# Optimization experiments

Hardware: AMD Instinct MI355X
Metric: run time of the kernel (lower is better)

## Reference

```python
import jax
import jax.numpy as jnp
from jax import lax

D_MODEL = 1024
BATCH = 2
SEQ = 16384
DEPTH = 4

CTX_LEN = 256
GRID_W = 64
HEAD_DIM = 64
GROUP_HEADS = 4
GROUP_W = GROUP_HEADS * HEAD_DIM
N_MIXERS = 4
MIX_W = N_MIXERS * GROUP_W
MLA_Q_RANK = 256
MLA_KV_RANK = 128
MLA_NOPE = 64
MLA_ROPE = 32
MLA_V = 64
MLA_BLOCK = 128
RET_CHUNK = 128
NA_KR = 8
NA_KC = 16
SWA_KV_HEADS = 2
SWA_WINDOW = 128
SWA_BLOCK = 128
FFN_HIDDEN = ((8 * D_MODEL + 3 * 256 - 1) // (3 * 256)) * 256
ROPE_THETA = 10000.0
EPS = 1e-6
NEG_INF = -1e30

IN_SIZES = (MLA_Q_RANK, MLA_KV_RANK, MLA_ROPE,
            GROUP_W, GROUP_W, GROUP_W, GROUP_W, GROUP_W,
            GROUP_W, GROUP_W, GROUP_W,
            GROUP_W, SWA_KV_HEADS * HEAD_DIM, SWA_KV_HEADS * HEAD_DIM)
IN_W = sum(IN_SIZES)
IN_SPLIT = tuple(sum(IN_SIZES[:i + 1]) for i in range(len(IN_SIZES) - 1))


def rms_norm(x, g):
    xf = x.astype(jnp.float32)
    y = xf * lax.rsqrt(jnp.mean(xf * xf, axis=-1, keepdims=True) + EPS)
    return (y * g.astype(jnp.float32)).astype(x.dtype)


def head_rms(t):
    return t * lax.rsqrt(jnp.mean(t * t, axis=-1, keepdims=True) + EPS)


def heads(t, h):
    b, n, _ = t.shape
    return t.reshape(b, n, h, -1).transpose(0, 2, 1, 3)


def merge_heads(t):
    b, h, n, d = t.shape
    return t.transpose(0, 2, 1, 3).reshape(b, n, h * d)


def rope_1d(x, pos):
    d = x.shape[-1]
    inv = ROPE_THETA ** (-jnp.arange(0, d, 2, dtype=jnp.float32) / d)
    ang = pos.astype(jnp.float32)[:, None] * inv[None, :]
    cos, sin = jnp.cos(ang), jnp.sin(ang)
    xf = x.astype(jnp.float32)
    x1, x2 = xf[..., : d // 2], xf[..., d // 2:]
    return jnp.concatenate([x1 * cos - x2 * sin, x2 * cos + x1 * sin], axis=-1).astype(x.dtype)


def rope_2d(x, row, col):
    h = x.shape[-1] // 2
    return jnp.concatenate([rope_1d(x[..., :h], row), rope_1d(x[..., h:], col)], axis=-1)


def softmax_attend(q, k, v, scale, sink=None):
    s = jnp.einsum('bhqd,bhkd->bhqk', q, k, preferred_element_type=jnp.float32) * scale
    if sink is not None:
        s = jnp.concatenate([s, jnp.broadcast_to(sink.astype(jnp.float32)[None, :, None, None], s.shape[:-1] + (1,))], axis=-1)
    p = jax.nn.softmax(s, axis=-1)
    if sink is not None:
        p = p[..., :-1]
    return jnp.einsum('bhqk,bhkd->bhqd', p.astype(v.dtype), v)


def mla_mixer(xcq, xckv, xkr, ycq, yckv, ykr, row, col, q_norm, w_uq, kv_norm, w_ukv):
    H = GROUP_HEADS
    scale = (MLA_NOPE + MLA_ROPE) ** -0.5

    def qkv(cq, ckv, kr, rotate):
        q = heads(rms_norm(cq, q_norm) @ w_uq, H)
        kv = heads(rms_norm(ckv, kv_norm) @ w_ukv, H)
        q_nope, q_rope = q[..., :MLA_NOPE], q[..., MLA_NOPE:]
        k_nope, v = kv[..., :MLA_NOPE], kv[..., MLA_NOPE:]
        k_rope = kr[:, None]
        if rotate:
            q_rope = rope_2d(q_rope, row, col)
            k_rope = rope_2d(k_rope, row, col)
        k_rope = jnp.broadcast_to(k_rope, k_nope.shape[:-1] + (MLA_ROPE,))
        return (jnp.concatenate([q_nope, q_rope], axis=-1),
                jnp.concatenate([k_nope, k_rope], axis=-1), v)

    qx, kx, vx = qkv(xcq, xckv, xkr, True)
    qy, ky, vy = qkv(ycq, yckv, ykr, False)
    k_all = jnp.concatenate([kx, ky], axis=2)
    v_all = jnp.concatenate([vx, vy], axis=2)
    B, _, S, dq = qx.shape
    nb = S // MLA_BLOCK
    qb = jnp.moveaxis(qx.reshape(B, H, nb, MLA_BLOCK, dq), 2, 0)
    ob = lax.map(lambda qblk: softmax_attend(qblk, k_all, v_all, scale), qb)
    ox = jnp.moveaxis(ob, 0, 2).reshape(B, H, S, MLA_V)
    oy = softmax_attend(qy, ky, vy, scale)
    return merge_heads(ox), merge_heads(oy)


def retention_scan(q, k, v, log_g, state0):
    B, H, T, _ = q.shape
    C = RET_CHUNK
    n = T // C
    i = jnp.arange(C, dtype=jnp.float32)
    diff = i[:, None] - i[None, :]
    lg = log_g[:, None, None]
    inner_decay = jnp.where(diff >= 0, jnp.exp(lg * jnp.maximum(diff, 0.0)), 0.0)
    q_decay = jnp.exp(lg * (i + 1.0)[:, None])
    k_decay = jnp.exp(lg * (C - 1.0 - i)[:, None])
    chunk_decay = jnp.exp(lg * C)

    def chunks(t):
        return jnp.moveaxis(t.reshape(B, H, n, C, t.shape[-1]), 2, 0)

    def step(state, inp):
        qc, kc, vc = inp
        att = jnp.einsum('bhid,bhjd->bhij', qc, kc) * inner_decay
        out = (jnp.einsum('bhij,bhjd->bhid', att, vc)
               + jnp.einsum('bhid,bhde->bhie', qc, state) * q_decay)
        state = state * chunk_decay + jnp.einsum('bhjd,bhje->bhde', kc * k_decay, vc)
        return state, out

    state, out = lax.scan(step, state0, (chunks(q), chunks(k), chunks(v)))
    return jnp.moveaxis(out, 0, 2).reshape(B, H, T, v.shape[-1]), state


def retention_mixer(xq, xk, xv, xgf, xgb, yq, yk, yv, ygf, ygb, decay, row, col):
    H = GROUP_HEADS
    f32 = jnp.float32
    kscale = HEAD_DIM ** -0.5
    q = rope_2d(heads(xq, H), row, col).astype(f32)
    k = rope_2d(heads(xk, H), row, col).astype(f32) * kscale
    v = heads(xv, H).astype(f32)
    qy = heads(yq, H).astype(f32)
    ky = heads(yk, H).astype(f32) * kscale
    vy = heads(yv, H).astype(f32)
    log_g = jax.nn.log_sigmoid(decay.astype(f32))
    zero = jnp.zeros((q.shape[0], H, HEAD_DIM, HEAD_DIM), f32)
    flip = lambda t: jnp.flip(t, axis=2)
    yf, sf = retention_scan(qy, ky, vy, log_g[0], zero)
    of, _ = retention_scan(q, k, v, log_g[0], sf)
    yb, sb = retention_scan(flip(qy), flip(ky), flip(vy), log_g[1], zero)
    ob, _ = retention_scan(flip(q), flip(k), flip(v), log_g[1], sb)

    def gate_merge(o_f, o_b, gf, gb):
        out = (head_rms(o_f) * jax.nn.silu(heads(gf, H).astype(f32))
               + head_rms(flip(o_b)) * jax.nn.silu(heads(gb, H).astype(f32)))
        return merge_heads(out).astype(gf.dtype)

    return gate_merge(of, ob, xgf, xgb), gate_merge(yf, yb, ygf, ygb)


def na_mixer(xq, xk, xv, yq, yk, yv, rpb):
    B, S, _ = xq.shape
    H, d = GROUP_HEADS, HEAD_DIM
    rows = S // GRID_W
    kr = min(NA_KR, rows)
    scale = d ** -0.5
    q = xq.reshape(B, rows, GRID_W, H, d)
    k = xk.reshape(B, rows, GRID_W, H, d)
    v = xv.reshape(B, rows, GRID_W, H, d)
    r = jnp.arange(rows)
    r0 = jnp.clip(r - kr // 2, 0, rows - kr)
    row_idx = r0[:, None] + jnp.arange(kr)[None, :]
    kg = k[:, row_idx]
    vg = v[:, row_idx]
    c = jnp.arange(GRID_W)
    c0 = jnp.clip(c - NA_KC // 2, 0, GRID_W - NA_KC)
    col_in = (c[None, :] >= c0[:, None]) & (c[None, :] < c0[:, None] + NA_KC)
    dr = row_idx - r[:, None] + NA_KR - 1
    dc = jnp.clip(c[None, :] - c[:, None], -(NA_KC - 1), NA_KC - 1) + NA_KC - 1
    bias = rpb[:, dr[:, None, :, None], dc[None, :, None, :]].astype(jnp.float32)
    s_loc = jnp.einsum('brchd,brkwhd->bhrckw', q, kg, preferred_element_type=jnp.float32) * scale + bias
    s_loc = jnp.where(col_in[:, None, :], s_loc, NEG_INF)
    kyh = yk.reshape(B, -1, H, d)
    vyh = yv.reshape(B, -1, H, d)
    s_ctx = jnp.einsum('brchd,blhd->bhrcl', q, kyh, preferred_element_type=jnp.float32) * scale
    n_loc = kr * GRID_W
    p = jax.nn.softmax(jnp.concatenate([s_loc.reshape(B, H, rows, GRID_W, n_loc), s_ctx], axis=-1), axis=-1)
    p_loc = p[..., :n_loc].reshape(B, H, rows, GRID_W, kr, GRID_W).astype(xv.dtype)
    p_ctx = p[..., n_loc:].astype(xv.dtype)
    ox = (jnp.einsum('bhrckw,brkwhd->brchd', p_loc, vg)
          + jnp.einsum('bhrcl,blhd->brchd', p_ctx, vyh)).reshape(B, S, H * d)
    oy = softmax_attend(heads(yq, H), heads(yk, H), heads(yv, H), scale)
    return ox, merge_heads(oy)


def swa_mixer(xq, xk, xv, yq, yk, yv, sink, row, col):
    B, S, _ = xq.shape
    Hq, Hk = GROUP_HEADS, SWA_KV_HEADS
    G = Hq // Hk
    d = HEAD_DIM
    Bl = SWA_BLOCK
    nb = S // Bl
    scale = d ** -0.5
    q = rope_2d(heads(xq, Hq), row, col)
    k = rope_2d(heads(xk, Hk), row, col)
    v = heads(xv, Hk)
    qb = q.reshape(B, Hk, G, nb, Bl, d)

    def window(t):
        tp = jnp.pad(t, ((0, 0), (0, 0), (Bl, Bl), (0, 0))).reshape(B, Hk, nb + 2, Bl, d)
        return jnp.concatenate([tp[:, :, :-2], tp[:, :, 1:-1], tp[:, :, 2:]], axis=3)

    kw, vw = window(k), window(v)
    qi = jnp.arange(Bl)
    j = jnp.arange(3 * Bl)
    blk = jnp.arange(nb)
    key_pos = (blk[:, None] - 1) * Bl + j[None, :]
    delta = j[None, :] - Bl - qi[:, None]
    valid = (jnp.abs(delta) <= SWA_WINDOW)[None] & ((key_pos >= 0) & (key_pos < S))[:, None, :]
    s_win = jnp.einsum('bkgnqd,bknjd->bkgnqj', qb, kw, preferred_element_type=jnp.float32) * scale
    s_win = jnp.where(valid, s_win, NEG_INF)
    ky = heads(yk, Hk)
    vy = heads(yv, Hk)
    L = ky.shape[2]
    s_ctx = jnp.einsum('bkgnqd,bkld->bkgnql', qb, ky, preferred_element_type=jnp.float32) * scale
    s_sink = jnp.broadcast_to(sink.astype(jnp.float32).reshape(Hk, G, 1, 1, 1), (B, Hk, G, nb, Bl, 1))
    p = jax.nn.softmax(jnp.concatenate([s_win, s_ctx, s_sink], axis=-1), axis=-1)
    ox = (jnp.einsum('bkgnqj,bknjd->bkgnqd', p[..., :3 * Bl].astype(xv.dtype), vw)
          + jnp.einsum('bkgnql,bkld->bkgnqd', p[..., 3 * Bl:3 * Bl + L].astype(xv.dtype), vy))
    ox = ox.reshape(B, Hq, S, d)
    oy = softmax_attend(heads(yq, Hq), jnp.repeat(ky, G, axis=1), jnp.repeat(vy, G, axis=1), scale, sink)
    return merge_heads(ox), merge_heads(oy)


def token_mixers(px, py, row, col, mla_q_norm, mla_w_uq, mla_kv_norm, mla_w_ukv, ret_decay, na_rpb, swa_sink):
    xs = jnp.split(px, IN_SPLIT, axis=-1)
    ys = jnp.split(py, IN_SPLIT, axis=-1)
    mla_x, mla_y = mla_mixer(xs[0], xs[1], xs[2], ys[0], ys[1], ys[2], row, col,
                             mla_q_norm, mla_w_uq, mla_kv_norm, mla_w_ukv)
    ret_x, ret_y = retention_mixer(xs[3], xs[4], xs[5], xs[6], xs[7],
                                   ys[3], ys[4], ys[5], ys[6], ys[7], ret_decay, row, col)
    na_x, na_y = na_mixer(xs[8], xs[9], xs[10], ys[8], ys[9], ys[10], na_rpb)
    swa_x, swa_y = swa_mixer(xs[11], xs[12], xs[13], ys[11], ys[12], ys[13], swa_sink, row, col)
    return (jnp.concatenate([mla_x, ret_x, na_x, swa_x], axis=-1),
            jnp.concatenate([mla_y, ret_y, na_y, swa_y], axis=-1))


def swiglu(h, w1, w3, w2):
    return (jax.nn.silu(h @ w1) * (h @ w3)) @ w2

# ... rest of the reference not shown
```

## Files before the change

### kernel.hip

```cpp
#include <hip/hip_runtime.h>
#include <hip/hip_cooperative_groups.h>
#include <cstdio>
#include <cstdint>
namespace cg = cooperative_groups;

#ifndef MULTI_LAUNCH
#define MULTI_LAUNCH 0
#endif

typedef unsigned short bf16_t;
typedef short bf16x8 __attribute__((ext_vector_type(8)));
typedef short s16x4 __attribute__((ext_vector_type(4)));
typedef float f32x4 __attribute__((ext_vector_type(4)));
typedef float f32x2 __attribute__((ext_vector_type(2)));
typedef __bf16 bf2_t __attribute__((ext_vector_type(2)));
typedef unsigned u32x4 __attribute__((ext_vector_type(4)));
typedef unsigned u32x2 __attribute__((ext_vector_type(2)));
#define MK4(a,b,c,d) ((u32x4){(a),(b),(c),(d)})
#define MK2(a,b) ((u32x2){(a),(b)})

#define NROWS 33280
#define NLAT 32768
#define PW 3072
#define LOG2E 1.4426950408889634f
// ... 155 lines not shown
      float inv = exp2f(-(float)(2 * i) / 16.f * 13.287712379549449f);
      float ang = (float)pos * inv;
      float n = rintf(ang * 0.15915494309189535f);
      float r = fmaf(-n, 6.28318548202514648f, ang); r = fmaf(-n, -1.74845553146951715e-07f, r);
      p.rope32[(pos * 8 + i) * 2] = cosf(r); p.rope32[(pos * 8 + i) * 2 + 1] = sinf(r);
    }
  }
}

__device__ void norm_phase(const Params& p, int l, int which, int bid, int nb) {
  const int wave = otid() >> 6, lane = otid() & 63;
  const float* g = (which == 0 ? p.norm1_g : p.norm2_g) + l * 1024;
  for (int row = bid * 4 + wave; row < NROWS; row += nb * 4) {
    const float* src = which == 0 ? xsrc(p, l, row) : xrow(p, row);
    const float* md = p.mod + (size_t)(l * 3 + modv(row)) * 6144 + which * 3072;
    f32x4 v[4]; float ss = 0.f;
#pragma unroll
    for (int i = 0; i < 4; ++i) { v[i] = *(const f32x4*)(src + i * 256 + lane * 4); ss += v[i][0] * v[i][0] + v[i][1] * v[i][1] + v[i][2] * v[i][2] + v[i][3] * v[i][3]; }
    ss = wave_sum(ss);
    float rinv = rsqrtf(ss * (1.f / 1024.f) + 1e-6f);
#pragma unroll
    for (int i = 0; i < 4; ++i) {
      int col = i * 256 + lane * 4;
      f32x4 g4 = *(const f32x4*)(g + col), sh = *(const f32x4*)(md + col), sc = *(const f32x4*)(md + 1024 + col);
      f32x4 y;
#pragma unroll
      for (int j = 0; j < 4; ++j) y[j] = (v[i][j] * rinv * g4[j]) * (1.f + sc[j]) + sh[j];
      *(u32x2*)(p.ACT + (size_t)row * 1024 + col) = MK2(pack2(y[0], y[1]), pack2(y[2], y[3]));
    }
  }
}

__device__ void final_norm_phase(const Params& p, int bid, int nb) {
  const int wave = otid() >> 6, lane = otid() & 63;
  for (int row = bid * 4 + wave; row < NLAT; row += nb * 4) {
    float* src = p.out + (size_t)row * 1024;
    f32x4 v[4]; float ss = 0.f;
#pragma unroll
    for (int i = 0; i < 4; ++i) { v[i] = *(const f32x4*)(src + i * 256 + lane * 4); ss += v[i][0] * v[i][0] + v[i][1] * v[i][1] + v[i][2] * v[i][2] + v[i][3] * v[i][3]; }
    ss = wave_sum(ss);
    float rinv = rsqrtf(ss * (1.f / 1024.f) + 1e-6f);
#pragma unroll
    for (int i = 0; i < 4; ++i) {
      int col = i * 256 + lane * 4;
      f32x4 g4 = *(const f32x4*)(p.final_g + col);
      f32x4 y;
#pragma unroll
      for (int j = 0; j < 4; ++j) y[j] = v[i][j] * rinv * g4[j];
      *(f32x4*)(src + col) = y;
    }
  }
}

#define GSTR 72
template <class Epi>
__device__ __forceinline__ void gemm_tile(const bf16_t* __restrict__ A, int lda, const bf16_t* __restrict__ Bt, int ldb, int K, int m0, int n0,
                                          const Epi& epi, char* lds) {
  bf16_t* As = (bf16_t*)lds;
  bf16_t* Bs = As + 2 * 128 * GSTR;
  const int tid = otid(), wave = tid >> 6, lane = tid & 63, wm = wave >> 1, wn = wave & 1, lr = lane & 15, quad = lane >> 4;
  const int lrow = tid >> 3, lch = tid & 7;
  rsrc_t gar = mkbuf(A + (size_t)m0 * lda), gbr = mkbuf(Bt + (size_t)n0 * ldb);
  unsigned aoff[4], boff[4];
#pragma unroll
  for (int i = 0; i < 4; ++i) { aoff[i] = (unsigned)((lrow + 32 * i) * lda + lch * 8) * 2u; boff[i] = (unsigned)((lrow + 32 * i) * ldb + lch * 8) * 2u; }
  u32x4 ra0[4], rb0[4], ra1[4], rb1[4];
  f32x4 acc[4][4];
#pragma unroll
  for (int i = 0; i < 4; ++i)
#pragma unroll
    for (int j = 0; j < 4; ++j) acc[i][j] = (f32x4){0.f, 0.f, 0.f, 0.f};
  const int nk = K >> 6;
#pragma unroll
  for (int i = 0; i < 4; ++i) { ra0[i] = bload16(gar, aoff[i], 0); rb0[i] = bload16(gbr, boff[i], 0); }
#pragma unroll
  for (int i = 0; i < 4; ++i) { ra1[i] = bload16(gar, aoff[i], 128u); rb1[i] = bload16(gbr, boff[i], 128u); }
  __syncthreads();
#pragma unroll
  for (int i = 0; i < 4; ++i) { *(u32x4*)(As + (lrow + 32 * i) * GSTR + lch * 8) = ra0[i]; *(u32x4*)(Bs + (lrow + 32 * i) * GSTR + lch * 8) = rb0[i]; }
  __syncthreads();
  const bf16_t* as0 = As + (wm * 64 + lr) * GSTR + quad * 8;
  const bf16_t* bs0 = Bs + (wn * 64 + lr) * GSTR + quad * 8;
#define GEMM_COMPUTE(BUF)                                                                                         \
  {                                                                                                               \
    const bf16_t* as = as0 + (BUF) * 128 * GSTR;                                                                  \
    const bf16_t* bs = bs0 + (BUF) * 128 * GSTR;                                                                  \
    _Pragma("unroll") for (int ks = 0; ks < 2; ++ks) {                                                            \
      bf16x8 af[4], bfr[4];                                                                                       \
      _Pragma("unroll") for (int i = 0; i < 4; ++i) {                                                             \
        af[i] = *(const bf16x8*)(as + i * 16 * GSTR + ks * 32);                                                   \
        bfr[i] = *(const bf16x8*)(bs + i * 16 * GSTR + ks * 32);                                                  \
      }                                                                                                           \
      _Pragma("unroll") for (int mi = 0; mi < 4; ++mi)                                                            \
        _Pragma("unroll") for (int ni = 0; ni < 4; ++ni) acc[mi][ni] = mfma16(bfr[ni], af[mi], acc[mi][ni]);      \
    }                                                                                                             \
  }
  for (int kt = 0; kt < nk; kt += 2) {
    if (kt + 2 < nk) {
      const unsigned so = (unsigned)(kt + 2) * 128u;
#pragma unroll
      for (int i = 0; i < 4; ++i) { ra0[i] = bload16(gar, aoff[i], so); rb0[i] = bload16(gbr, boff[i], so); }
    }
    GEMM_COMPUTE(0)
#pragma unroll
    for (int i = 0; i < 4; ++i) { *(u32x4*)(As + 128 * GSTR + (lrow + 32 * i) * GSTR + lch * 8) = ra1[i]; *(u32x4*)(Bs + 128 * GSTR + (lrow + 32 * i) * GSTR + lch * 8) = rb1[i]; }
    __syncthreads();
    if (kt + 3 < nk) {
      const unsigned so = (unsigned)(kt + 3) * 128u;
#pragma unroll
      for (int i = 0; i < 4; ++i) { ra1[i] = bload16(gar, aoff[i], so); rb1[i] = bload16(gbr, boff[i], so); }
    }
    GEMM_COMPUTE(1)
    if (kt + 2 < nk) {
#pragma unroll
      for (int i = 0; i < 4; ++i) { *(u32x4*)(As + (lrow + 32 * i) * GSTR + lch * 8) = ra0[i]; *(u32x4*)(Bs + (lrow + 32 * i) * GSTR + lch * 8) = rb0[i]; }
    }
    __syncthreads();
  }
#undef GEMM_COMPUTE
  epi(acc, m0 + wm * 64, n0 + wn * 64, lr, quad);
}

__device__ __forceinline__ void tile_coord(int t, int nN, int& pm, int& pn) {
  int gsz = 20 * nN; int g = t / gsz, r = t % gsz; pm = g * 20 + (r % 20); pn = r / 20;
}

struct EpiWin {
  bf16_t* P;
  __device__ __forceinline__ void operator()(f32x4 (&acc)[4][4], int mb, int nbs, int lr, int quad) const {
#pragma unroll
    for (int mi = 0; mi < 4; ++mi) {
      bf16_t* rp = P + (size_t)(mb + mi * 16 + lr) * PW + nbs + quad * 4;
#pragma unroll
      for (int ni = 0; ni < 4; ++ni) *(u32x2*)(rp + ni * 16) = MK2(pack2(acc[mi][ni][0], acc[mi][ni][1]), pack2(acc[mi][ni][2], acc[mi][ni][3]));
    }
  }
};

struct EpiResid {
  const Params* p; int l; int goff; int use_src;
  __device__ __forceinline__ void operator()(f32x4 (&acc)[4][4], int mb, int nbs, int lr, int quad) const {
#pragma unroll
    for (int mi = 0; mi < 4; ++mi) {
      int row = mb + mi * 16 + lr;
      const float* gate = p->mod + (size_t)(l * 3 + modv(row)) * 6144 + goff;
      const float* src = use_src ? xsrc(*p, l, row) : xrow(*p, row);
      float* dst = xrow(*p, row);
#pragma unroll
      for (int ni = 0; ni < 4; ++ni) {
        int col = nbs + ni * 16 + quad * 4;
        f32x4 g4 = *(const f32x4*)(gate + col), x4 = *(const f32x4*)(src + col);
#pragma unroll
        for (int j = 0; j < 4; ++j) x4[j] += g4[j] * acc[mi][ni][j];
        *(f32x4*)(dst + col) = x4;
      }
    }
  }
};

struct EpiFfn1 {
  bf16_t* U;
  __device__ __forceinline__ void operator()(f32x4 (&acc)[4][4], int mb, int nbs, int lr, int quad) const {
#pragma unroll
    for (int mi = 0; mi < 4; ++mi) {
      int row = mb + mi * 16 + lr;
#pragma unroll
      for (int pr = 0; pr < 2; ++pr) {
        int ucol = ((nbs + pr * 32) >> 5) * 16 + quad * 4;
        float u[4];
#pragma unroll
        for (int j = 0; j < 4; ++j) u[j] = silu_f(acc[mi][2 * pr][j]) * acc[mi][2 * pr + 1][j];
        *(u32x2*)(U + (size_t)row * 2816 + ucol) = MK2(pack2(u[0], u[1]), pack2(u[2], u[3]));
      }
    }
  }
};

struct EpiUq {
// ... 150 lines not shown
    }
  }
#pragma unroll
  for (int dir = 0; dir < 2; ++dir) {
    float* ks = p.Ksum + ((size_t)(dir * 260 + c) * 4 + h) * 4096;
#pragma unroll
    for (int dt = 0; dt < 4; ++dt)
#pragma unroll
      for (int j = 0; j < 4; ++j) ks[(wave * 16 + quad * 4 + j) * 64 + dt * 16 + lr] = acc[dir][dt][j];
  }
}

__device__ void swa_rope_item(const Params& p, int mt) {
  const int tid = otid();
  for (int idx = tid; idx < 128 * 24; idx += 256) {
    int r = idx / 24, pp = idx % 24;
    int row = mt * 128 + r, tok = row & 16383, prow = tok >> 6, pcol = tok & 63;
    int hd = pp >> 2, pr = pp & 3;
    bf16_t* base = p.P + (size_t)row * PW + (hd < 4 ? C_SQ + hd * 64 : C_SK + (hd - 4) * 64);
    float o1[8], o2[8]; int c0;
    rope64_pair_vals(base, pr, prow, pcol, p.rope64, true, o1, o2, c0);
    *(u32x4*)(base + c0 * 8) = pack8(o1); *(u32x4*)(base + (c0 + 2) * 8) = pack8(o2);
  }
}

__device__ void mla_krope_item(const Params& p, int m0, int h) {
  const int tid = otid();
  int row = m0 + (tid >> 1), part = tid & 1;
  bool latent = row < NLAT;
  int tok = row & 16383, pos = part == 0 ? (tok >> 6) : (tok & 63);
  const bf16_t* src = p.P + (size_t)row * PW + C_KR + part * 16;
  u32x4 a = *(const u32x4*)src, b = *(const u32x4*)(src + 8);
  unsigned aw[4] = {a.x, a.y, a.z, a.w}, bw[4] = {b.x, b.y, b.z, b.w};
  float o1[8], o2[8];
#pragma unroll
  for (int e = 0; e < 8; ++e) {
    float x1 = (e & 1) ? hi_f(aw[e >> 1]) : lo_f(aw[e >> 1]);
    float x2 = (e & 1) ? hi_f(bw[e >> 1]) : lo_f(bw[e >> 1]);
    if (latent) {
      float cs = p.rope32[(pos * 8 + e) * 2], sn = p.rope32[(pos * 8 + e) * 2 + 1];
      o1[e] = x1 * cs - x2 * sn; o2[e] = x2 * cs + x1 * sn;
    } else { o1[e] = x1; o2[e] = x2; }
  }
  int b_, key; mla_key_of_row(row, b_, key);
  bf16_t* dst = p.Km + ((size_t)(b_ * 4 + h) * 16640 + key) * 96 + 64 + part * 16;
  *(u32x4*)dst = pack8(o1); *(u32x4*)(dst + 8) = pack8(o2);
}

struct KVT { const bf16_t* k; const bf16_t* v; };

template <int DQK, bool SOFTMAX, bool PLAIN, class TileFn, class MaskFn>
__device__ __forceinline__ void attn_core(const bf16x8 (&qf)[2][DQK / 32], int ntiles, const TileFn& tf, int ldk, int ldv, const MaskFn& mk,
                                          f32x4 (&o)[4][2], float (&m)[2], float (&l)[2], char* lds) {
  constexpr int KSTR = DQK + 8, NKS = DQK / 32, KCH = DQK / 8, NKL = (64 * KCH) / 256;
  bf16_t* Kl = (bf16_t*)lds;
  bf16_t* Vl = Kl + 2 * 64 * KSTR;
  const int tid = otid(), wave = tid >> 6, lane = tid & 63, lr = lane & 15, quad = lane >> 4;
  u32x4 rk[NKL], rv[2];
  unsigned koff[NKL], voff[2];
#pragma unroll
  for (int i = 0; i < NKL; ++i) { int c = tid + i * 256, r = c / KCH, ch = c % KCH; koff[i] = (unsigned)(r * ldk + ch * 8) * 2u; }
#pragma unroll
  for (int i = 0; i < 2; ++i) { int c = tid + i * 256, r = c >> 3, ch = c & 7; voff[i] = (unsigned)(r * ldv + ch * 8) * 2u; }
  __syncthreads();
  {
    KVT kv = tf(0);
    rsrc_t kr = mkbuf(kv.k), vr = mkbuf(kv.v);
#pragma unroll
    for (int i = 0; i < NKL; ++i) rk[i] = bload16(kr, koff[i], 0);
#pragma unroll
    for (int i = 0; i < 2; ++i) rv[i] = bload16(vr, voff[i], 0);
#pragma unroll
    for (int i = 0; i < NKL; ++i) { int c = tid + i * 256, r = c / KCH, ch = c % KCH; *(u32x4*)(Kl + r * KSTR + ch * 8) = rk[i]; }
#pragma unroll
    for (int i = 0; i < 2; ++i) { int c = tid + i * 256, r = c >> 3, ch = c & 7; *(u32x4*)(Vl + r * VSTR + ch * 8) = rv[i]; }
  }
  __syncthreads();
  for (int t = 0; t < ntiles; ++t) {
    const int cur = t & 1;
    if (t + 1 < ntiles) {
      KVT kv = tf(t + 1);
      rsrc_t kr = mkbuf(kv.k), vr = mkbuf(kv.v);
#pragma unroll
      for (int i = 0; i < NKL; ++i) rk[i] = bload16(kr, koff[i], 0);
#pragma unroll
      for (int i = 0; i < 2; ++i) rv[i] = bload16(vr, voff[i], 0);
    }
    f32x4 s[4][2];
#pragma unroll
    for (int kt = 0; kt < 4; ++kt) { s[kt][0] = (f32x4){0.f, 0.f, 0.f, 0.f}; s[kt][1] = (f32x4){0.f, 0.f, 0.f, 0.f}; }
    const bf16_t* kb = Kl + cur * 64 * KSTR + lr * KSTR + quad * 8;
    {
      bf16x8 kfa[NKS][4];
#pragma unroll
      for (int ks = 0; ks < NKS; ++ks)
#pragma unroll
        for (int kt = 0; kt < 4; ++kt) kfa[ks][kt] = *(const bf16x8*)(kb + kt * 16 * KSTR + ks * 32);
#pragma unroll
      for (int ks = 0; ks < NKS; ++ks)
#pragma unroll
        for (int kt = 0; kt < 4; ++kt) {
          s[kt][0] = mfma16(kfa[ks][kt], qf[0][ks], s[kt][0]);
          s[kt][1] = mfma16(kfa[ks][kt], qf[1][ks], s[kt][1]);
        }
    }
    if (!PLAIN) {
#pragma unroll
// ... 148 lines not shown
  int nw = hi - lo + 1;
  NaTiles tf{p.P, b, h, lo, nw};
  NaMask mk{rpbL, nw, lo, qr0, 0.125f * LOG2E};
  attn_core<64, true, false>(qf, nw + 4, tf, PW, PW, mk, o, m, ls, lds);
  attn_store(o, m, ls, false, 0.f, p.ACT + (size_t)r0 * 1024 + 512 + h * 64, 1024);
}

struct SwaTiles { const bf16_t* P; int b, kvh, nlo, nwt;
  __device__ __forceinline__ KVT operator()(int t) const {
    size_t row = t < nwt ? (size_t)b * 16384 + (size_t)(nlo * 128 + t * 64) : (size_t)NLAT + b * 256 + (size_t)(t - nwt) * 64;
    return KVT{P + row * PW + C_SK + kvh * 64, P + row * PW + C_SV + kvh * 64}; } };
struct SwaMask { int nwt, koff  ; float sl2;
  __device__ __forceinline__ float operator()(int t, int qi, int kj, float s) const {
    if (t >= nwt) return s * sl2;
    int delta = koff + t * 64 + kj - qi;
    return (delta <= 128 && delta >= -128) ? s * sl2 : -INFINITY; } };

__device__ void swa_item(const Params& p, int l, int b, int hq, int n, bool ctxq, char* lds) {
  int r0 = ctxq ? NLAT + b * 256 + n * 128 : b * 16384 + n * 128;
  bf16x8 qf[2][2];
  load_q<2>(qf, p.P + (size_t)r0 * PW + C_SQ + hq * 64, PW);
  f32x4 o[4][2]; float m[2] = {-1e30f, -1e30f}, ls[2] = {0.f, 0.f};
#pragma unroll
  for (int dt = 0; dt < 4; ++dt) { o[dt][0] = (f32x4){0.f, 0.f, 0.f, 0.f}; o[dt][1] = (f32x4){0.f, 0.f, 0.f, 0.f}; }
  int nlo = 0, nwt = 0;
  if (!ctxq) { nlo = max(n - 1, 0); int nhi = min(n + 1, 127); nwt = (nhi - nlo + 1) * 2; }
  SwaTiles tf{p.P, b, hq >> 1, nlo, nwt};
  SwaMask mk{nwt, (nlo - n) * 128, 0.125f * LOG2E};
  attn_core<64, true, false>(qf, nwt + 4, tf, PW, PW, mk, o, m, ls, lds);
  float sink = p.swa_sink[l * 4 + hq] * LOG2E;
  attn_store(o, m, ls, true, sink, p.ACT + (size_t)r0 * 1024 + 768 + hq * 64, 1024);
}

__device__ void na_ctx_item(const Params& p, int b, int h, int n, char* lds) {
  int r0 = NLAT + b * 256 + n * 128;
  bf16x8 qf[2][2];
  load_q<2>(qf, p.P + (size_t)r0 * PW + C_NQ + h * 64, PW);
  f32x4 o[4][2]; float m[2] = {-1e30f, -1e30f}, ls[2] = {0.f, 0.f};
#pragma unroll
  for (int dt = 0; dt < 4; ++dt) { o[dt][0] = (f32x4){0.f, 0.f, 0.f, 0.f}; o[dt][1] = (f32x4){0.f, 0.f, 0.f, 0.f}; }
  NaTiles tf{p.P, b, h, 0, 0};
  MaskScale mk{0.125f * LOG2E};
  attn_core<64, true, true>(qf, 4, tf, PW, PW, mk, o, m, ls, lds);
  attn_store(o, m, ls, false, 0.f, p.ACT + (size_t)r0 * 1024 + 512 + h * 64, 1024);
}

__device__ void ret_scan_item(const Params& p, int l, int combo, int part) {
  int dir = combo >> 3, b = (combo >> 2) & 1, h = combo & 3;
  float d = p.ret_decay[l * 8 + dir * 4 + h];
  float lg = -log1pf(__expf(-d)) * LOG2E;
  float gC = exp2f(lg * 128.f);
  int idx = part * 1024 + otid() * 4;
  f32x4 S = (f32x4){0.f, 0.f, 0.f, 0.f};
#pragma unroll 4
  for (int step = 0; step < 130; ++step) {
    int chunk;
    if (dir == 0) chunk = step < 2 ? 256 + 2 * b + step : b * 128 + (step - 2);
    else chunk = step < 2 ? 256 + 2 * b + 1 - step : b * 128 + 127 - (step - 2);
    size_t off = ((size_t)(dir * 260 + chunk) * 4 + h) * 4096 + idx;
    *(u32x2*)(p.St + off) = MK2(pack2(S[0], S[1]), pack2(S[2], S[3]));
    f32x4 kv = *(const f32x4*)(p.Ksum + off);
#pragma unroll
    for (int j = 0; j < 4; ++j) S[j] = S[j] * gC + kv[j];
  }
}

struct RetMask { float lg; int dir;
  __device__ __forceinline__ float operator()(int t, int qi, int kj, float s) const {
    int j = t * 64 + kj; int df = dir == 0 ? qi - j : j - qi;
    return df >= 0 ? s * 0.125f * __builtin_amdgcn_exp2f(lg * (float)df) : 0.f; } };

__device__ void ret_out_item(const Params& p, int l, int c, int h, char* lds) {
  const int lane = otid() & 63, wave = otid() >> 6, lr = lane & 15, quad = lane >> 4;
  int r0 = c * 128;
  bf16x8 qf[2][2];
  load_q<2>(qf, p.P + (size_t)r0 * PW + C_RQ + h * 64, PW);
  f32x4 res[4][2];
#pragma unroll
  for (int dt = 0; dt < 4; ++dt) { res[dt][0] = (f32x4){0.f, 0.f, 0.f, 0.f}; res[dt][1] = (f32x4){0.f, 0.f, 0.f, 0.f}; }
  TileContig tf{p.P + (size_t)r0 * PW + C_RK + h * 64, p.P + (size_t)r0 * PW + C_RV + h * 64, (size_t)64 * PW, (size_t)64 * PW};
#pragma unroll 1
  for (int dir = 0; dir < 2; ++dir) {
    float d = p.ret_decay[l * 8 + dir * 4 + h];
    float lg = -log1pf(__expf(-d)) * LOG2E;
    f32x4 o[4][2]; float m[2] = {0.f, 0.f}, ls[2] = {0.f, 0.f};
#pragma unroll
    for (int dt = 0; dt < 4; ++dt) { o[dt][0] = (f32x4){0.f, 0.f, 0.f, 0.f}; o[dt][1] = (f32x4){0.f, 0.f, 0.f, 0.f}; }
    rsrc_t str = mkbuf(p.St + ((size_t)(dir * 260 + c) * 4 + h) * 4096);
#pragma unroll
    for (int ks = 0; ks < 2; ++ks)
#pragma unroll
      for (int et = 0; et < 4; ++et) {
        bf16x8 af = __builtin_bit_cast(bf16x8, bload16(str, (unsigned)(lr * 64 + quad * 8) * 2u, (unsigned)(et * 16 * 64 + ks * 32) * 2u));
        o[et][0] = mfma16(af, qf[0][ks], o[et][0]);
        o[et][1] = mfma16(af, qf[1][ks], o[et][1]);
      }
#pragma unroll
    for (int qt = 0; qt < 2; ++qt) {
      int i = wave * 32 + qt * 16 + lr;
      float qdec = exp2f(lg * (float)(dir == 0 ? i + 1 : 128 - i));
#pragma unroll
      for (int et = 0; et < 4; ++et)
#pragma unroll
        for (int j = 0; j < 4; ++j) o[et][qt][j] *= qdec;
    }
    __builtin_amdgcn_sched_barrier(0);
    RetMask mk{lg, dir};
    attn_core<64, false, false>(qf, 2, tf, PW, PW, mk, o, m, ls, lds);
    __builtin_amdgcn_sched_barrier(0);
#pragma unroll
    for (int qt = 0; qt < 2; ++qt) {
      int i = wave * 32 + qt * 16 + lr;
      float ss = 0.f;
#pragma unroll
      for (int et = 0; et < 4; ++et)
#pragma unroll
// ... 51 lines not shown
#pragma unroll
        for (unsigned j = 0; j < 16; ++j) { const unsigned c = xb_ld(&bar[XB_XCNT(j)]); sum += c; cnt += (c > 0u) ? 1u : 0u; mine = (j == x) ? c : mine; }
        if (sum == G) break;
        __builtin_amdgcn_s_sleep(1);
        if ((++sp & 255u) == 0u) { if (xb_ld(&bar[XB_TMO])) break; if (sp > XB_SPIN_CAP) { atomicAdd(&bar[XB_TMO], 1u); break; } }
    }
    nloc = mine > 0u ? mine : 1u; nx = cnt > 0u ? cnt : 1u;
}
__device__ __forceinline__ void xcd_barrier(const XcdBarrier& b) {
    asm volatile("s_waitcnt vmcnt(0)" ::: "memory");
    __syncthreads();
    if (threadIdx.x == 0) {
        unsigned* bar = b.bar;
        __builtin_amdgcn_s_waitcnt(0);
        unsigned nloc = b.st[0], nx = b.st[1];
        if (nloc == 0u) { xcd_barrier_complete(bar, b.x, nloc, nx); b.st[0] = nloc; b.st[1] = nx; }
        const unsigned old = xb_add(&bar[XB_XSUB(b.x)], 1u);
        const unsigned gen = old / nloc;
        if (old + 1u == (gen + 1u) * nloc) {
            __builtin_amdgcn_fence(__ATOMIC_RELEASE, "agent");
            asm volatile("s_waitcnt vmcnt(0)" ::: "memory");
            const unsigned og = xb_add(&bar[XB_TOP], 1u);
            const unsigned tg = og / nx;
            if (og + 1u == (tg + 1u) * nx) xb_add(&bar[XB_TOPGEN], 1u);
            else XB_SPIN(xb_ld(&bar[XB_TOPGEN]) == tg, bar);
            __builtin_amdgcn_fence(__ATOMIC_ACQUIRE, "agent");
            xb_add(&bar[XB_XGEN(b.x)], 1u);
            asm volatile("s_waitcnt vmcnt(0)" ::: "memory");
        } else {
            XB_SPIN(xb_ld(&bar[XB_XGEN(b.x)]) == gen, bar);
            __builtin_amdgcn_fence(__ATOMIC_ACQUIRE, "agent");
            asm volatile("s_waitcnt vmcnt(0)" ::: "memory");
        }
    }
    __syncthreads();
}

__device__ void run_phase(const Params& p, int ph, int bid, int nb, char* lds) {
#ifndef CM
#define CM 0xff
#endif
#ifndef PH_MASK
#define PH_MASK 0xfffff
#endif
  if (ph == 0) { if (PH_MASK & (1<<9)) prologue_phase(p, bid, nb, lds); return; }
  if (ph == 37) { if (PH_MASK & (1<<10)) final_norm_phase(p, bid, nb); return; }
  const int l = (ph - 1) / 9, sp = (ph - 1) % 9;
  const bf16_t* W = p.W + (size_t)l * W_LAYER;
  if (!((PH_MASK >> sp) & 1)) return;
  switch (sp) {
    case 0: norm_phase(p, l, 0, bid, nb); break;
    case 1: {
      EpiWin epi{p.P};
      for (int t = bid; t < 260 * 24; t += nb) { int pm, pn; tile_coord(t, 24, pm, pn); gemm_tile(p.ACT, 1024, W + WO_IN, 1024, 1024, pm * 128, pn * 128, epi, lds); }
    } break;
    case 2: {
      EpiUq eq{&p}; EpiUkv ekv{&p};
      const int n0 = 260 * 4, n1 = n0 + 260 * 4, n2 = n1 + 260 * 3, n3 = n2 + 256;
      for (int t = bid; t < n3; t += nb) {
        if (t < n0) ret_prep_item(p, l, t >> 2, t & 3, lds);
        else if (t < n1) { int u = t - n0, pm = u >> 2, h = u & 3; gemm_tile(p.P + C_CKV, PW, W + WO_UKV, 128, 128, pm * 128, h * 128, ekv, lds); mla_krope_item(p, pm * 128, h); }
        else if (t < n2) { int u = t - n1, pm = u / 3, pn = u % 3; gemm_tile(p.P + C_CQ, PW, W + WO_UQ, 256, 256, pm * 128, pn * 128, eq, lds); }
        else swa_rope_item(p, t - n2);
      }
    } break;
    case 3: {
      const int n0 = 1024, n1 = n0 + 64, n2 = n1 + 16, n3 = n2 + 1024, n4 = n3 + 16, n5 = n4 + 1024, n6 = n5 + 16;
      for (int t = bid; t < n6; t += nb) {
        if (t < n0) { int b = t >> 9, h = (t >> 7) & 3, q = t & 127; if (CM & 1) mla_item(p, b, h, q, false, lds); }
        else if (t < n1) { int u = t - n0; if (CM & 2) ret_scan_item(p, l, u >> 2, u & 3); }
        else if (t < n2) { int u = t - n1; if (CM & 1) mla_item(p, u >> 3, (u >> 1) & 3, u & 1, true, lds); }
        else if (t < n3) { int u = t - n2; if (CM & 4) na_item(p, l, u >> 9, (u >> 7) & 3, u & 127, lds); }
        else if (t < n4) { int u = t - n3; if (CM & 8) na_ctx_item(p, u >> 3, (u >> 1) & 3, u & 1, lds); }
        else if (t < n5) { int u = t - n4; if (CM & 16) swa_item(p, l, u >> 9, (u >> 7) & 3, u & 127, false, lds); }
        else { int u = t - n5; if (CM & 16) swa_item(p, l, u >> 3, (u >> 1) & 3, u & 1, true, lds); }
      }
    } break;
    case 4: for (int t = bid; t < 260 * 4; t += nb) ret_out_item(p, l, t >> 2, t & 3, lds); break;
    case 5: {
      EpiResid epi{&p, l, 2048, 1};
      for (int t = bid; t < 260 * 8; t += nb) { int pm, pn; tile_coord(t, 8, pm, pn); gemm_tile(p.ACT, 1024, W + WO_OUT, 1024, 1024, pm * 128, pn * 128, epi, lds); }
    } break;
    case 6: norm_phase(p, l, 1, bid, nb); break;
    case 7: {
      EpiFfn1 epi{p.P};
      for (int t = bid; t < 260 * 44; t += nb) { int pm, pn; tile_coord(t, 44, pm, pn); gemm_tile(p.ACT, 1024, W + WO_13, 1024, 1024, pm * 128, pn * 128, epi, lds); }
    } break;
    case 8: {
      EpiResid epi{&p, l, 5120, 0};
      for (int t = bid; t < 260 * 8; t += nb) { int pm, pn; tile_coord(t, 8, pm, pn); gemm_tile(p.P, 2816, W + WO_2, 2816, 2816, pm * 128, pn * 128, epi, lds); }
    } break;
  }
}

__global__ void __launch_bounds__(256, 2) mega_kernel(Params p, int ph_lo, int ph_hi) {
  __shared__ __attribute__((aligned(16))) char lds[LDS_BYTES];
  __shared__ u32x4 xb_words;
#ifndef REP_MASK
#define REP_MASK 0
#endif
  if (ph_lo < 0) cg::this_grid().sync();
  if (threadIdx.x == 0) xb_words = (u32x4){0u, 0u, 0u, 0u};
  __syncthreads();
  XcdBarrier xb; xb.bar = p.bar; xb.x = 0; xb.st = (volatile LAS unsigned*)&xb_words;
  if (ph_hi - ph_lo > 1) xb = xcd_barrier_post(p.bar, (volatile LAS unsigned*)&xb_words);
  for (int ph = ph_lo; ph < ph_hi; ++ph) {
    const int reps = (REP_MASK && ph >= 1 && ph <= 36 && ((REP_MASK >> ((ph - 1) % 9)) & 1)) ? 2 : 1;
    for (int r = 0; r < reps; ++r) {
      run_phase(p, ph, blockIdx.x, gridDim.x, lds);
      if (r + 1 < reps || ph + 1 < ph_hi) xcd_barrier(xb);
#ifdef EXTRA_SYNC
      for (int e = 0; e < EXTRA_SYNC; ++e) xcd_barrier(xb);
#endif
    }
  }
}

extern "C" void kernel_launch(void* const* d_in, const int* in_sizes, int n_in, void* d_out, int out_size, void* d_ws, size_t ws_size,
                              hipStream_t stream) {
  Params p{};
  const float** f = (const float**)&p;
  for (int i = 0; i < 21; ++i) f[i] = (const float*)d_in[i];
  p.out = (float*)d_out;
  char* w = (char*)d_ws; size_t off = 0;
  auto take = [&](size_t bytes) { char* r = w + off; off += (bytes + 255) & ~(size_t)255; return r; };
  p.Y = (float*)take((size_t)512 * 1024 * 4);
  p.ACT = (bf16_t*)take((size_t)NROWS * 1024 * 2);
  p.P = (bf16_t*)take((size_t)NROWS * PW * 2);
  p.Qm = (bf16_t*)take((size_t)NROWS * 384 * 2);
  p.Km = (bf16_t*)take((size_t)8 * 16640 * 96 * 2);
  p.Vm = (bf16_t*)take((size_t)8 * 16640 * 64 * 2);
  p.Ksum = (float*)take((size_t)2 * 260 * 4 * 4096 * 4);
  p.St = (bf16_t*)take((size_t)2 * 260 * 4 * 4096 * 2);
  p.W = (bf16_t*)take((size_t)4 * W_LAYER * 2);
  p.mod = (float*)take((size_t)4 * 3 * 6144 * 4);
  p.rope64 = (float*)take(256 * 16 * 2 * 4);
  p.rope32 = (float*)take(256 * 8 * 2 * 4);
  p.bar = (unsigned*)take(XCD_BAR_WORDS * 4);
  if (off > ws_size) { fprintf(stderr, "workspace too small: need %zu have %zu\n", off, ws_size); return; }
#if MULTI_LAUNCH
  for (int ph = 0; ph < 38; ++ph) hipLaunchKernelGGL(mega_kernel, dim3(512), dim3(256), 0, stream, p, ph, ph + 1);
#else
  static int grid_blocks = 0;
// ... 16 lines not shown
```

Before: 11.74 ms.

## Swizzle GEMM LDS, XCD-aware tile order, dynamic attention queue, batched retention scan

The GEMM tile drops the padded LDS stride in favour of an XOR swizzle of 16-byte chunks, which frees LDS and is meant to avoid bank conflicts. Tile indices are now remapped so each XCD gets contiguous groups of M tiles, using a smaller group size of 8, to improve L2 reuse. The mixer phase replaces its static round-robin with atomic work queues, giving MLA per-(batch, head) counters rotated by XCD, to balance uneven items. The retention scan batches 13 loads ahead of the dependent recurrence, and attention K/V padding grows. The atomic counters depend on p.bar slots being zeroed every call, and the added barriers per item cost some overhead.

```diff
diff --git a/kernel.hip b/kernel.hip
--- a/kernel.hip
+++ b/kernel.hip
@@ -231,14 +231,14 @@
   }
 }
 
-#define GSTR 72
+#define GSTR 64
 template <class Epi>
 __device__ __forceinline__ void gemm_tile(const bf16_t* __restrict__ A, int lda, const bf16_t* __restrict__ Bt, int ldb, int K, int m0, int n0,
                                           const Epi& epi, char* lds) {
   bf16_t* As = (bf16_t*)lds;
   bf16_t* Bs = As + 2 * 128 * GSTR;
   const int tid = otid(), wave = tid >> 6, lane = tid & 63, wm = wave >> 1, wn = wave & 1, lr = lane & 15, quad = lane >> 4;
-  const int lrow = tid >> 3, lch = tid & 7;
+  const int lrow = tid >> 3, lch = tid & 7, wch = lch ^ (lrow & 7);
   rsrc_t gar = mkbuf(A + (size_t)m0 * lda), gbr = mkbuf(Bt + (size_t)n0 * ldb);
   unsigned aoff[4], boff[4];
 #pragma unroll
@@ -256,10 +256,11 @@
   for (int i = 0; i < 4; ++i) { ra1[i] = bload16(gar, aoff[i], 128u); rb1[i] = bload16(gbr, boff[i], 128u); }
   __syncthreads();
 #pragma unroll
-  for (int i = 0; i < 4; ++i) { *(u32x4*)(As + (lrow + 32 * i) * GSTR + lch * 8) = ra0[i]; *(u32x4*)(Bs + (lrow + 32 * i) * GSTR + lch * 8) = rb0[i]; }
+  for (int i = 0; i < 4; ++i) { *(u32x4*)(As + (lrow + 32 * i) * GSTR + wch * 8) = ra0[i]; *(u32x4*)(Bs + (lrow + 32 * i) * GSTR + wch * 8) = rb0[i]; }
   __syncthreads();
-  const bf16_t* as0 = As + (wm * 64 + lr) * GSTR + quad * 8;
-  const bf16_t* bs0 = Bs + (wn * 64 + lr) * GSTR + quad * 8;
+  const int rsw = (quad ^ (lr & 7)) * 8;
+  const bf16_t* as0 = As + (wm * 64 + lr) * GSTR;
+  const bf16_t* bs0 = Bs + (wn * 64 + lr) * GSTR;
 #define GEMM_COMPUTE(BUF)                                                                                         \
   {                                                                                                               \
     const bf16_t* as = as0 + (BUF) * 128 * GSTR;                                                                  \
@@ -267,8 +268,8 @@
     _Pragma("unroll") for (int ks = 0; ks < 2; ++ks) {                                                            \
       bf16x8 af[4], bfr[4];                                                                                       \
       _Pragma("unroll") for (int i = 0; i < 4; ++i) {                                                             \
-        af[i] = *(const bf16x8*)(as + i * 16 * GSTR + ks * 32);                                                   \
-        bfr[i] = *(const bf16x8*)(bs + i * 16 * GSTR + ks * 32);                                                  \
+        af[i] = *(const bf16x8*)(as + i * 16 * GSTR + (rsw ^ (ks * 32)));                                         \
+        bfr[i] = *(const bf16x8*)(bs + i * 16 * GSTR + (rsw ^ (ks * 32)));                                        \
       }                                                                                                           \
       _Pragma("unroll") for (int mi = 0; mi < 4; ++mi)                                                            \
         _Pragma("unroll") for (int ni = 0; ni < 4; ++ni) acc[mi][ni] = mfma16(bfr[ni], af[mi], acc[mi][ni]);      \
@@ -282,7 +283,7 @@
     }
     GEMM_COMPUTE(0)
 #pragma unroll
-    for (int i = 0; i < 4; ++i) { *(u32x4*)(As + 128 * GSTR + (lrow + 32 * i) * GSTR + lch * 8) = ra1[i]; *(u32x4*)(Bs + 128 * GSTR + (lrow + 32 * i) * GSTR + lch * 8) = rb1[i]; }
+    for (int i = 0; i < 4; ++i) { *(u32x4*)(As + 128 * GSTR + (lrow + 32 * i) * GSTR + wch * 8) = ra1[i]; *(u32x4*)(Bs + 128 * GSTR + (lrow + 32 * i) * GSTR + wch * 8) = rb1[i]; }
     __syncthreads();
     if (kt + 3 < nk) {
       const unsigned so = (unsigned)(kt + 3) * 128u;
@@ -292,7 +293,7 @@
     GEMM_COMPUTE(1)
     if (kt + 2 < nk) {
 #pragma unroll
-      for (int i = 0; i < 4; ++i) { *(u32x4*)(As + (lrow + 32 * i) * GSTR + lch * 8) = ra0[i]; *(u32x4*)(Bs + (lrow + 32 * i) * GSTR + lch * 8) = rb0[i]; }
+      for (int i = 0; i < 4; ++i) { *(u32x4*)(As + (lrow + 32 * i) * GSTR + wch * 8) = ra0[i]; *(u32x4*)(Bs + (lrow + 32 * i) * GSTR + wch * 8) = rb0[i]; }
     }
     __syncthreads();
   }
@@ -301,8 +302,11 @@
 }
 
 __device__ __forceinline__ void tile_coord(int t, int nN, int& pm, int& pn) {
-  int gsz = 20 * nN; int g = t / gsz, r = t % gsz; pm = g * 20 + (r % 20); pn = r / 20;
-}
+  const int nM = 260, GM = 8;
+  int gsz = GM * nN; int g = t / gsz, r = t % gsz; int fm = g * GM; int gm = min(GM, nM - fm);
+  pm = fm + (r % gm); pn = r / gm;
+}
+__device__ __forceinline__ int xcd_tile(int round, int bid, int nb) { return round * nb + (bid & 7) * (nb >> 3) + (bid >> 3); }
 
 struct EpiWin {
   bf16_t* P;
@@ -559,7 +563,7 @@
 template <int DQK, bool SOFTMAX, bool PLAIN, class TileFn, class MaskFn>
 __device__ __forceinline__ void attn_core(const bf16x8 (&qf)[2][DQK / 32], int ntiles, const TileFn& tf, int ldk, int ldv, const MaskFn& mk,
                                           f32x4 (&o)[4][2], float (&m)[2], float (&l)[2], char* lds) {
-  constexpr int KSTR = DQK + 8, NKS = DQK / 32, KCH = DQK / 8, NKL = (64 * KCH) / 256;
+  constexpr int KSTR = DQK + 16, NKS = DQK / 32, KCH = DQK / 8, NKL = (64 * KCH) / 256;
   bf16_t* Kl = (bf16_t*)lds;
   bf16_t* Vl = Kl + 2 * 64 * KSTR;
   const int tid = otid(), wave = tid >> 6, lane = tid & 63, lr = lane & 15, quad = lane >> 4;
@@ -814,16 +818,23 @@
   float gC = exp2f(lg * 128.f);
   int idx = part * 1024 + otid() * 4;
   f32x4 S = (f32x4){0.f, 0.f, 0.f, 0.f};
-#pragma unroll 4
-  for (int step = 0; step < 130; ++step) {
-    int chunk;
-    if (dir == 0) chunk = step < 2 ? 256 + 2 * b + step : b * 128 + (step - 2);
-    else chunk = step < 2 ? 256 + 2 * b + 1 - step : b * 128 + 127 - (step - 2);
-    size_t off = ((size_t)(dir * 260 + chunk) * 4 + h) * 4096 + idx;
-    *(u32x2*)(p.St + off) = MK2(pack2(S[0], S[1]), pack2(S[2], S[3]));
-    f32x4 kv = *(const f32x4*)(p.Ksum + off);
-#pragma unroll
-    for (int j = 0; j < 4; ++j) S[j] = S[j] * gC + kv[j];
+  const size_t dbase = ((size_t)dir * 260 * 4 + h) * 4096 + idx;
+#pragma unroll 1
+  for (int s0 = 0; s0 < 130; s0 += 13) {
+    f32x4 kv[13]; int ch[13];
+#pragma unroll
+    for (int u = 0; u < 13; ++u) {
+      int step = s0 + u;
+      if (dir == 0) ch[u] = step < 2 ? 256 + 2 * b + step : b * 128 + (step - 2);
+      else ch[u] = step < 2 ? 256 + 2 * b + 1 - step : b * 128 + 127 - (step - 2);
+      kv[u] = *(const f32x4*)(p.Ksum + dbase + (size_t)ch[u] * 16384);
+    }
+#pragma unroll
+    for (int u = 0; u < 13; ++u) {
+      *(u32x2*)(p.St + dbase + (size_t)ch[u] * 16384) = MK2(pack2(S[0], S[1]), pack2(S[2], S[3]));
+#pragma unroll
+      for (int j = 0; j < 4; ++j) S[j] = S[j] * gC + kv[u][j];
+    }
   }
 }
 
@@ -981,7 +992,7 @@
     case 0: norm_phase(p, l, 0, bid, nb); break;
     case 1: {
       EpiWin epi{p.P};
-      for (int t = bid; t < 260 * 24; t += nb) { int pm, pn; tile_coord(t, 24, pm, pn); gemm_tile(p.ACT, 1024, W + WO_IN, 1024, 1024, pm * 128, pn * 128, epi, lds); }
+      for (int rd = 0;; ++rd) { int t = xcd_tile(rd, bid, nb); if (t >= 260 * 24) break; int pm, pn; tile_coord(t, 24, pm, pn); gemm_tile(p.ACT, 1024, W + WO_IN, 1024, 1024, pm * 128, pn * 128, epi, lds); }
     } break;
     case 2: {
       EpiUq eq{&p}; EpiUkv ekv{&p};
@@ -994,30 +1005,47 @@
       }
     } break;
     case 3: {
-      const int n0 = 1024, n1 = n0 + 64, n2 = n1 + 16, n3 = n2 + 1024, n4 = n3 + 16, n5 = n4 + 1024, n6 = n5 + 16;
-      for (int t = bid; t < n6; t += nb) {
-        if (t < n0) { int b = t >> 9, h = (t >> 7) & 3, q = t & 127; if (CM & 1) mla_item(p, b, h, q, false, lds); }
-        else if (t < n1) { int u = t - n0; if (CM & 2) ret_scan_item(p, l, u >> 2, u & 3); }
-        else if (t < n2) { int u = t - n1; if (CM & 1) mla_item(p, u >> 3, (u >> 1) & 3, u & 1, true, lds); }
-        else if (t < n3) { int u = t - n2; if (CM & 4) na_item(p, l, u >> 9, (u >> 7) & 3, u & 127, lds); }
+      int* slot = (int*)(lds + LDS_BYTES - 16);
+      if (bid < 64) { if (CM & 2) ret_scan_item(p, l, bid >> 2, bid & 3); }
+      const int x = bid & 7;
+      for (int pass = 0; pass < 8; ++pass) {
+        const int cmb = (x + pass) & 7;
+        for (;;) {
+          __syncthreads();
+          if (otid() == 0) *slot = (int)atomicAdd(p.bar + 8 + l * 8 + cmb, 1u);
+          __syncthreads();
+          const int q = *slot;
+          if (q >= 128) break;
+          if (CM & 1) mla_item(p, cmb >> 2, cmb & 3, q, false, lds);
+        }
+      }
+      const int n1 = 1024, n2 = n1 + 1024, n3 = n2 + 16, n4 = n3 + 16, n5 = n4 + 16;
+      for (;;) {
+        __syncthreads();
+        if (otid() == 0) *slot = (int)atomicAdd(p.bar + l, 1u);
+        __syncthreads();
+        const int t = *slot;
+        if (t >= n5) break;
+        if (t < n1) { int u = t; if (CM & 4) na_item(p, l, u >> 9, (u >> 7) & 3, u & 127, lds); }
+        else if (t < n2) { int u = t - n1; if (CM & 16) swa_item(p, l, u >> 9, (u >> 7) & 3, u & 127, false, lds); }
+        else if (t < n3) { int u = t - n2; if (CM & 1) mla_item(p, u >> 3, (u >> 1) & 3, u & 1, true, lds); }
         else if (t < n4) { int u = t - n3; if (CM & 8) na_ctx_item(p, u >> 3, (u >> 1) & 3, u & 1, lds); }
-        else if (t < n5) { int u = t - n4; if (CM & 16) swa_item(p, l, u >> 9, (u >> 7) & 3, u & 127, false, lds); }
-        else { int u = t - n5; if (CM & 16) swa_item(p, l, u >> 3, (u >> 1) & 3, u & 1, true, lds); }
+        else { int u = t - n4; if (CM & 16) swa_item(p, l, u >> 3, (u >> 1) & 3, u & 1, true, lds); }
       }
     } break;
     case 4: for (int t = bid; t < 260 * 4; t += nb) ret_out_item(p, l, t >> 2, t & 3, lds); break;
     case 5: {
       EpiResid epi{&p, l, 2048, 1};
-      for (int t = bid; t < 260 * 8; t += nb) { int pm, pn; tile_coord(t, 8, pm, pn); gemm_tile(p.ACT, 1024, W + WO_OUT, 1024, 1024, pm * 128, pn * 128, epi, lds); }
+      for (int rd = 0;; ++rd) { int t = xcd_tile(rd, bid, nb); if (t >= 260 * 8) break; int pm, pn; tile_coord(t, 8, pm, pn); gemm_tile(p.ACT, 1024, W + WO_OUT, 1024, 1024, pm * 128, pn * 128, epi, lds); }
     } break;
     case 6: norm_phase(p, l, 1, bid, nb); break;
     case 7: {
       EpiFfn1 epi{p.P};
-      for (int t = bid; t < 260 * 44; t += nb) { int pm, pn; tile_coord(t, 44, pm, pn); gemm_tile(p.ACT, 1024, W + WO_13, 1024, 1024, pm * 128, pn * 128, epi, lds); }
+      for (int rd = 0;; ++rd) { int t = xcd_tile(rd, bid, nb); if (t >= 260 * 44) break; int pm, pn; tile_coord(t, 44, pm, pn); gemm_tile(p.ACT, 1024, W + WO_13, 1024, 1024, pm * 128, pn * 128, epi, lds); }
     } break;
     case 8: {
       EpiResid epi{&p, l, 5120, 0};
-      for (int t = bid; t < 260 * 8; t += nb) { int pm, pn; tile_coord(t, 8, pm, pn); gemm_tile(p.P, 2816, W + WO_2, 2816, 2816, pm * 128, pn * 128, epi, lds); }
+      for (int rd = 0;; ++rd) { int t = xcd_tile(rd, bid, nb); if (t >= 260 * 8) break; int pm, pn; tile_coord(t, 8, pm, pn); gemm_tile(p.P, 2816, W + WO_2, 2816, 2816, pm * 128, pn * 128, epi, lds); }
     } break;
   }
 }
```

Result: faster. 11.31 ms (-3.6%).
